# Kernel optimization log

Hardware: AMD Instinct MI355X
Metric: run time of the kernel (lower is better)

## Reference

```python
import math
import jax, jax.numpy as jnp
from jax import lax

D_MODEL = 1024
BATCH = 4
SEQ = 4096
DEPTH = 4
DEC_BATCH = 128
DEC_SEQ = 4
PAST_LEN = 2048
PAGE_SIZE = 128

N_MIXERS = 3
N_A = (DEPTH + 2) // 3
N_B = (DEPTH + 1) // 3
N_C = DEPTH // 3
DEEPNORM_ALPHA = (2 * DEPTH) ** 0.25
DEEPNORM_BETA = (8 * DEPTH) ** -0.25
LN_EPS = 1e-5
NORM_EPS = 1e-6
D_FF = 2816
PLE_DIM = 256
A_CHUNK = 128
A_INNER = 2 * D_MODEL
A_GROUPS = 16
A_GROUP_DIM = A_INNER // A_GROUPS
GDN_H = 8
GDN_DK = D_MODEL // GDN_H
GDN_DV = D_MODEL // GDN_H
GDN_WK = GDN_H * GDN_DK
GDN_WV = GDN_H * GDN_DV
GDN_QKV = 2 * GDN_WK + GDN_WV
GDN_PROJ = GDN_QKV + GDN_WV + 2 * GDN_H
GDN_CONV = 4
GDN_CHUNK = 64
NSA_H = 16
NSA_DH = D_MODEL // NSA_H
NSA_G = 4
NSA_HG = NSA_H // NSA_G
NSA_L_CMP = 32
NSA_L_SLC = 64
NSA_CMP_PER_SLC = NSA_L_SLC // NSA_L_CMP
NSA_N_SEL = 16
NSA_WINDOW = 512
NSA_WIN_QBLK = 128
NSA_SEL_ROWS = 128
NSA_CMP_HID = 256
NSA_Q = NSA_H * NSA_DH
NSA_KV = NSA_G * NSA_DH
NSA_PROJ = NSA_Q + 6 * NSA_KV + 3 * NSA_H
NSA_FORCE = 100.0
NEG_INF = -1e30
NUM_BUCKETS = 32
MAX_DISTANCE = 128


def layer_norm(x, g, b):
    xf = x.astype(jnp.float32)
    mu = xf.mean(-1, keepdims=True)
    var = jnp.square(xf - mu).mean(-1, keepdims=True)
    y = (xf - mu) * lax.rsqrt(var + LN_EPS) * g.astype(jnp.float32) + b.astype(jnp.float32)
    return y.astype(x.dtype)


def rms_norm(x, g):
    xf = x.astype(jnp.float32)
    return xf * lax.rsqrt(jnp.square(xf).mean(-1, keepdims=True) + NORM_EPS) * g.astype(jnp.float32)


def l2_normalize(x):
    xf = x.astype(jnp.float32)
    return (xf * lax.rsqrt(jnp.square(xf).sum(-1, keepdims=True) + NORM_EPS)).astype(x.dtype)


def post_norm(x, y, g, b):
    return layer_norm(DEEPNORM_ALPHA * x + y, g, b)


def swiglu(x, w_up, w_down):
    a, b = jnp.split(x @ w_up, 2, axis=-1)
    return (jax.nn.silu(a) * b) @ w_down


def masked_softmax(logits, mask, axis=-1):
    p = jax.nn.softmax(jnp.where(mask, logits, NEG_INF), axis=axis)
    return jnp.where(mask, p, 0.0)


def t5_bucket(dist):
    n = jnp.maximum(dist, 0)
    max_exact = NUM_BUCKETS // 2
    nf = jnp.maximum(n, 1).astype(jnp.float32)
    large = max_exact + (jnp.log(nf / max_exact) / math.log(MAX_DISTANCE / max_exact)
                         * (NUM_BUCKETS - max_exact)).astype(jnp.int32)
    large = jnp.minimum(large, NUM_BUCKETS - 1)
    return jnp.where(n < max_exact, n, large)


def t5_bias(tab, dist):
    return tab.astype(jnp.float32)[t5_bucket(dist)]


def chunk_mlp_mixer(x, w_in, ln_g, ln_b, w_s, b_s, w_out):
    B, T, _ = x.shape
    h = jax.nn.gelu(x @ w_in)
    u, v = h[..., :A_INNER], h[..., A_INNER:]
    v = layer_norm(v, ln_g, ln_b)
    n_chunks = -(-T // A_CHUNK)
    vb = jnp.pad(v, ((0, 0), (0, n_chunks * A_CHUNK - T), (0, 0)))
    vb = vb.reshape(B, n_chunks, A_CHUNK, A_GROUPS, A_GROUP_DIM)
    causal = jnp.tril(jnp.ones((A_CHUNK, A_CHUNK), bool))
    w_causal = jnp.where(causal, w_s, 0.0)
    s = jnp.einsum('gts,bnsgd->bntgd', w_causal, vb) + b_s.T[:, :, None]
    s = s.reshape(B, n_chunks * A_CHUNK, A_INNER)[:, :T]
    return (u * s) @ w_out, v


def gated_delta_chunked(q, k, v, g, beta, s0):
    B, T, H, _ = q.shape
    DV = v.shape[-1]
    C = min(GDN_CHUNK, T)
    n = -(-T // C)
    pad = n * C - T

    def blocks(a):
        a = jnp.pad(a, [(0, 0), (0, pad)] + [(0, 0)] * (a.ndim - 2))
        a = a.reshape((B, n, C) + a.shape[2:])
        return jnp.moveaxis(a, (1, 3), (0, 2)).astype(jnp.float32)

    qc, kc, vc, gc, bc = blocks(q), blocks(k), blocks(v), blocks(g), blocks(beta)
    gcum = jnp.cumsum(gc, axis=-1)
    incl = jnp.tril(jnp.ones((C, C), bool))
    strict = jnp.tril(jnp.ones((C, C), bool), -1)
    diff = gcum[..., :, None] - gcum[..., None, :]
    decay = jnp.where(incl, jnp.exp(jnp.where(incl, diff, 0.0)), 0.0)
    kbeta = kc * bc[..., None]
    a_mat = jnp.where(strict, jnp.einsum('nbhid,nbhjd->nbhij', kbeta, kc) * decay, 0.0)
    eye = jnp.eye(C, dtype=jnp.float32)
    t_inv = lax.linalg.triangular_solve(a_mat + eye, jnp.broadcast_to(eye, a_mat.shape),
                                        left_side=True, lower=True, unit_diagonal=True)
    u = t_inv @ (vc * bc[..., None])
    w = t_inv @ (kbeta * jnp.exp(gcum)[..., None])
    qk = jnp.where(incl, jnp.einsum('nbhid,nbhjd->nbhij', qc, kc) * decay, 0.0)

    def step(s, inp):
        q_i, k_i, u_i, w_i, g_i, qk_i = inp
        v_new = u_i - w_i @ s
        o_i = (q_i * jnp.exp(g_i)[..., None]) @ s + qk_i @ v_new
        g_last = g_i[..., -1:]
        s = s * jnp.exp(g_last)[..., None] + jnp.einsum(
            'bhcd,bhce->bhde', k_i * jnp.exp(g_last - g_i)[..., None], v_new)
        return s, o_i

    s_final, o = lax.scan(step, s0.astype(jnp.float32), (qc, kc, u, w, gcum, qk))
    o = jnp.moveaxis(o, (0, 2), (1, 3)).reshape(B, n * C, H, DV)[:, :T]
    return o, s_final.astype(s0.dtype)


def gated_deltanet_mixer(x, conv_buf, s0, w_in, conv_w, a_log, dt_bias, norm_g, w_out):
    B, T, _ = x.shape
    proj = x @ w_in
    qkv = proj[..., :GDN_QKV]
    z = proj[..., GDN_QKV:GDN_QKV + GDN_WV]
    b_logit = proj[..., GDN_QKV + GDN_WV:GDN_QKV + GDN_WV + GDN_H]
    a_logit = proj[..., GDN_QKV + GDN_WV + GDN_H:]
    xc = jnp.concatenate([conv_buf.astype(qkv.dtype), qkv], axis=1)
    conv = xc[:, 0:T] * conv_w[0]
    for j in range(1, GDN_CONV):
        conv = conv + xc[:, j:j + T] * conv_w[j]
    qkv = jax.nn.silu(conv)
    new_buf = xc[:, -(GDN_CONV - 1):]
    q = l2_normalize(qkv[..., :GDN_WK].reshape(B, T, GDN_H, GDN_DK)) * (GDN_DK ** -0.5)
    k = l2_normalize(qkv[..., GDN_WK:2 * GDN_WK].reshape(B, T, GDN_H, GDN_DK))
    v = qkv[..., 2 * GDN_WK:].reshape(B, T, GDN_H, GDN_DV)
    beta = jax.nn.sigmoid(b_logit)
    g = -jnp.exp(a_log) * jax.nn.softplus(a_logit + dt_bias)
    o, s_new = gated_delta_chunked(q, k, v, g, beta, s0)
    o = rms_norm(o, norm_g) * jax.nn.silu(z.reshape(B, T, GDN_H, GDN_DV)).astype(jnp.float32)
    return o.astype(x.dtype).reshape(B, T, GDN_WV) @ w_out, new_buf, s_new


def nsa_compress(rows, pe, w1, w2):
    B, Tk, G, dh = rows.shape
    n_cmp = Tk // NSA_L_CMP
    blk = rows[:, :n_cmp * NSA_L_CMP].reshape(B, n_cmp, NSA_L_CMP, G, dh) + pe[:, None, :]
    flat = jnp.swapaxes(blk, 2, 3).reshape(B, n_cmp, G, NSA_L_CMP * dh)
    return jax.nn.gelu(flat @ w1) @ w2


def nsa_compressed_attn(q, q_pos, k_cmp, v_cmp, tab):
    B, T, H, dh = q.shape
    n_cmp = k_cmp.shape[1]
    qg = q.reshape(B, T, NSA_G, NSA_HG, dh)
    s = jnp.einsum('btghd,bngd->bghtn', qg, k_cmp).astype(jnp.float32) * (dh ** -0.5)
    blk_end = jnp.arange(n_cmp) * NSA_L_CMP + NSA_L_CMP - 1
    dist = q_pos[:, None] - blk_end[None, :]
    bias = t5_bias(tab, dist).reshape(T, n_cmp, NSA_G, NSA_HG).transpose(2, 3, 0, 1)
    p = masked_softmax(s + bias, dist >= 0)
    o = jnp.einsum('bghtn,bngd->btghd', p.astype(v_cmp.dtype), v_cmp).reshape(B, T, H, dh)
    return o, p


def nsa_select_blocks(p_cmp, q_pos, n_keys):
    n_slc = -(-n_keys // NSA_L_SLC)
    ps = p_cmp.sum(axis=2)
    ps = jnp.pad(ps, ((0, 0), (0, 0), (0, 0), (0, n_slc * NSA_CMP_PER_SLC - ps.shape[-1])))
    ps = ps.reshape(ps.shape[:3] + (n_slc, NSA_CMP_PER_SLC)).sum(-1)
    j = jnp.arange(n_slc)[None, :]
    jq = (q_pos // NSA_L_SLC)[:, None]
    forced = (j == 0) | (j == jq) | (j == jq - 1)
    score = jnp.where(forced, NSA_FORCE, jnp.where(j > jq, -1.0, ps))
    _, idx = lax.top_k(score, min(NSA_N_SEL, n_slc))
    return idx


def nsa_selected_attn(q, q_pos, k_slc, v_slc, blk_idx, tab):
    B, T, H, dh = q.shape
    Tk = k_slc.shape[1]
    n_slc = -(-Tk // NSA_L_SLC)
    n_sel = blk_idx.shape[-1]

    def to_blocks(a):
        a = jnp.pad(a, ((0, 0), (0, n_slc * NSA_L_SLC - Tk), (0, 0), (0, 0)))
        return a.reshape(B, n_slc, NSA_L_SLC, NSA_G, dh).transpose(0, 3, 1, 2, 4)

    kb, vb = to_blocks(k_slc), to_blocks(v_slc)
    N = B * T
    n_steps = -(-N // NSA_SEL_ROWS)
# ... rest of the reference not shown
```

## Files before the change

kernel.hip:

```cpp
#include <hip/hip_runtime.h>
#include <cstdio>
#include <cstdint>
namespace pg8 {
#define PG8_LAS __attribute__((address_space(3)))
typedef unsigned short bf16_t;
typedef short bf16x8 __attribute__((ext_vector_type(8)));
typedef float f32x4 __attribute__((ext_vector_type(4)));
typedef unsigned u32x4 __attribute__((ext_vector_type(4)));
constexpr int BM = 256, BK = 64, HALF = 128, HTB = HALF * BK * 2  , STAGE_BYTES = 8 * HTB, NXCD = 8, WGM = 8;

__host__ __device__ __forceinline__ int lds_byte(int r, int c) { const int st = (r >> 4) * 2 + (c >> 5), rr = r & 15, cc = c & 31, ob = rr * 64 + cc * 2; return st * 1024 + (ob ^ (((ob >> 9) & 1) << 5)); }
__host__ __device__ __forceinline__ void stage_rc(int b, int& R, int& C) { const int st = b / 1024, sb = b % 1024, swz = sb ^ (((sb >> 9) & 1) << 5); R = (st >> 1) * 16 + swz / 64; C = (st & 1) * 32 + (swz % 64) / 2; }
__host__ __device__ __forceinline__ int perm32(int rho) { const int n = rho >> 4, i = rho & 15; return 8 * (i >> 2) + 4 * n + (i & 3); }

struct Unit { int pm, pn; };
struct Gemm { const bf16_t* A; const bf16_t* Bt; int M, N, K; };

struct StaticOrder {
    int nM, nN, nwg, G, c;
    __host__ __device__ void init(int M, int N, int G_, int c_) { nM = M / BM; nN = N / BM; nwg = nM * nN; G = G_; c = c_; }
    __host__ __device__ bool next(int i, Unit& u) const {
        const long L = (long)i * G + c; if (L >= nwg) return false;
        int wgid = (int)L; { const int q = nwg / NXCD, r = nwg % NXCD, xcd = wgid % NXCD, off = wgid / NXCD; wgid = (xcd < r ? xcd * (q + 1) : r * (q + 1) + (xcd - r) * q) + off; }
        const int nig = WGM * nN, gid = wgid / nig, fm = gid * WGM, gsz = (nM - fm) < WGM ? (nM - fm) : WGM;
        u.pm = fm + ((wgid % nig) % gsz); u.pn = (wgid % nig) / gsz; return true;
    }
    __device__ __forceinline__ void a_ready(const Unit&) const {}
    __device__ __forceinline__ void done(const Unit&) const {}
};

__device__ __forceinline__ unsigned cvt_pk_bf16(float lo, float hi) { unsigned r; asm volatile("v_cvt_pk_bf16_f32 %0, %1, %2" : "=v"(r) : "v"(lo), "v"(hi)); return r; }
typedef unsigned u32x2 __attribute__((ext_vector_type(2)));
__device__ __forceinline__ float fast_sigmoid(float x) { return __frcp_rn(1.0f + __expf(-x)); }
__device__ __forceinline__ float silu_f(float x) { return x * fast_sigmoid(x); }
__device__ __forceinline__ float gelu_tanh_f(float x) { const float y = 1.5957691216057308f * (x + 0.044715f * x * x * x); return x * fast_sigmoid(y); }
__device__ __forceinline__ u32x2 pack4(f32x4 v) { u32x2 w; w.x = cvt_pk_bf16(v[0], v[1]); w.y = cvt_pk_bf16(v[2], v[3]); return w; }

struct EpiGate {
    static constexpr bool PERM = false, AFTER_DRAIN = false;
    bf16_t* H; int ldh;
    __device__ __forceinline__ void operator()(const f32x4 (&acc)[2][2][4][2], const Unit& u, int wr, int wc, int fr, int fq) const {
        const int row0 = u.pm * BM + wr * 64 + fr, col0 = u.pn * HALF + wc * 32 + 4 * fq;
#pragma unroll
        for (int ai = 0; ai < 2; ++ai)
#pragma unroll
            for (int m = 0; m < 4; ++m) { bf16_t* rowp = H + (size_t)(row0 + ai * HALF + m * 16) * ldh + col0;
#pragma unroll
                for (int n = 0; n < 2; ++n) { const f32x4 a = acc[ai][0][m][n], b = acc[ai][1][m][n]; f32x4 h;
#pragma unroll
                    for (int j = 0; j < 4; ++j) h[j] = silu_f(a[j]) * b[j];
                    *(u32x2*)(rowp + n * 16) = pack4(h); } }
    }
};
struct EpiResid {
    static constexpr bool PERM = false, AFTER_DRAIN = false;
    const float* X; float* PRE; float alpha, s;
    __device__ __forceinline__ void operator()(const f32x4 (&acc)[2][2][4][2], const Unit& u, int wr, int wc, int fr, int fq) const {
        const int row0 = u.pm * BM + wr * 64 + fr, col0 = u.pn * BM + wc * 32 + 4 * fq;
// ... 46 lines not shown
    __device__ __forceinline__ void operator()(const f32x4 (&acc)[2][2][4][2], const Unit& u, int wr, int wc, int fr, int fq) const {
        const int row0 = u.pm * BM + wr * 64 + fr; const bool isu = u.pn < 8; const int col0 = (isu ? u.pn : u.pn - 8) * BM + wc * 32 + 4 * fq;
#pragma unroll
        for (int ai = 0; ai < 2; ++ai)
#pragma unroll
            for (int m = 0; m < 4; ++m) { const size_t off = (size_t)(row0 + ai * HALF + m * 16) * 2048 + col0;
#pragma unroll
                for (int bj = 0; bj < 2; ++bj)
#pragma unroll
                    for (int n = 0; n < 2; ++n) { const f32x4 a = acc[ai][bj][m][n]; f32x4 y;
#pragma unroll
                        for (int j = 0; j < 4; ++j) y[j] = gelu_tanh_f(a[j]);
                        if (isu) *(u32x2*)(U + off + bj * HALF + n * 16) = pack4(y); else *(f32x4*)(V + off + bj * HALF + n * 16) = y; } }
    }
};
struct EpiCmp {
    static constexpr bool PERM = false, AFTER_DRAIN = false;
    bf16_t* HC;
    __device__ __forceinline__ void operator()(const f32x4 (&acc)[2][2][4][2], const Unit& u, int wr, int wc, int fr, int fq) const {
        const int row0 = u.pm * BM + wr * 64 + fr, col0 = u.pn * BM + wc * 32 + 4 * fq;
#pragma unroll
        for (int ai = 0; ai < 2; ++ai)
#pragma unroll
            for (int m = 0; m < 4; ++m) { bf16_t* rowp = HC + (size_t)(row0 + ai * HALF + m * 16) * 256 + col0;
#pragma unroll
                for (int bj = 0; bj < 2; ++bj)
#pragma unroll
                    for (int n = 0; n < 2; ++n) { const f32x4 a = acc[ai][bj][m][n]; f32x4 y;
#pragma unroll
                        for (int j = 0; j < 4; ++j) y[j] = gelu_tanh_f(a[j]);
                        *(u32x2*)(rowp + bj * HALF + n * 16) = pack4(y); } }
    }
};
template <class Epi, class Sched, bool ALIGN_EPI = false, bool SP2 = false>
__device__ __forceinline__ void gemm_phase(PG8_LAS unsigned char* lds, const Gemm g, const Sched& S, const Epi& E) {
    const int tid = threadIdx.x, wid = __builtin_amdgcn_readfirstlane(tid >> 6), lane = tid & 63, wr = wid >> 2, wc = wid & 3, fr = lane & 15, fq = lane >> 4;
    const int K = g.K, nt = K / BK;
    unsigned voffA[2], voffB[2];
#pragma unroll
    for (int i = 0; i < 2; ++i) { int R, C; stage_rc(tid * 16 + i * 8192, R, C); const int Rb = Epi::PERM ? ((R & ~31) + perm32(R & 31)) : R;
        voffA[i] = (unsigned)(R * K + C) * 2u; voffB[i] = (unsigned)(Rb * K + C) * 2u; }
    const size_t kstep = (size_t)(BK * 2);
    const size_t hstep = (size_t)HALF * K * 2;
    const size_t tstep = 2 * hstep;
    const unsigned ldsw = (unsigned)wid * 1024u;
    const int aoff = lds_byte(wr * 64 + fr, fq * 8), boff = lds_byte(wc * 32 + fr, fq * 8);
#define PG8_SA(b, h) (((b) * 2 + (h)) * HTB)
#define PG8_SB(b, h) ((4 + (b) * 2 + (h)) * HTB)
#define PG8_STAGE(bufoff, gbase, voff) do { _Pragma("unroll") for (int _i = 0; _i < 2; ++_i) \
        __builtin_amdgcn_global_load_lds((const unsigned*)((const char*)(gbase) + (voff)[_i]), (PG8_LAS unsigned*)(lds + (bufoff) + ldsw + _i * 8192), 16, 0, 0); } while (0)
#define PG8_LDA(dst, b, h) do { _Pragma("unroll") for (int m = 0; m < 4; ++m) _Pragma("unroll") for (int k = 0; k < 2; ++k) dst[m][k] = *(const PG8_LAS bf16x8*)(lds + PG8_SA(b, h) + aoff + m * 2048 + k * 1024); } while (0)
#define PG8_LDB(dst, b, h) do { _Pragma("unroll") for (int n = 0; n < 2; ++n) _Pragma("unroll") for (int k = 0; k < 2; ++k) dst[n][k] = *(const PG8_LAS bf16x8*)(lds + PG8_SB(b, h) + boff + n * 2048 + k * 1024); } while (0)
#define PG8_MMA(ai, bj, At, Bt) do { __builtin_amdgcn_s_setprio(1); _Pragma("unroll") for (int m = 0; m < 4; ++m) _Pragma("unroll") for (int n = 0; n < 2; ++n) _Pragma("unroll") for (int k = 0; k < 2; ++k) \
        acc[ai][bj][m][n] = __builtin_amdgcn_mfma_f32_16x16x32_bf16(Bt[n][k], At[m][k], acc[ai][bj][m][n], 0, 0, 0); __builtin_amdgcn_s_setprio(0); } while (0)
#define PG8_WAIT_V(n) asm volatile("s_waitcnt vmcnt(" #n ")" ::: "memory")
#define PG8_WAIT_L(n) asm volatile("s_waitcnt lgkmcnt(" #n ")" ::: "memory")
#define PG8_BAR __builtin_amdgcn_s_barrier()
#define PG8_SCHED __builtin_amdgcn_sched_barrier(0)
    Unit cur, nxt; int ui = 0;
    if (!S.next(0, cur)) return;
    f32x4 acc[2][2][4][2];
#pragma unroll
    for (int a = 0; a < 2; ++a)
#pragma unroll
        for (int b = 0; b < 2; ++b)
#pragma unroll
            for (int m = 0; m < 4; ++m)
#pragma unroll
                for (int n = 0; n < 2; ++n) acc[a][b][m][n] = (f32x4){0.f, 0.f, 0.f, 0.f};
    bf16x8 At[4][2], B0[2][2], B1[2][2];
    const char* cA = (const char*)g.A + (size_t)cur.pm * tstep; const char* cB = (const char*)g.Bt + (size_t)cur.pn * tstep;
    S.a_ready(cur);
    if constexpr (SP2) {
        PG8_STAGE(PG8_SB(0, 0), cB, voffB); PG8_STAGE(PG8_SB(0, 1), cB + hstep, voffB); PG8_STAGE(PG8_SA(0, 0), cA, voffA); PG8_STAGE(PG8_SA(0, 1), cA + hstep, voffA);
        if (wr == 1) PG8_BAR;
        PG8_WAIT_V(2); PG8_BAR;
        PG8_STAGE(PG8_SB(1, 0), cB + kstep, voffB); PG8_STAGE(PG8_SA(1, 0), cA + kstep, voffA); PG8_STAGE(PG8_SB(1, 1), cB + hstep + kstep, voffB);
        PG8_WAIT_V(6); PG8_BAR;
    } else {
        PG8_STAGE(PG8_SB(0, 0), cB, voffB); PG8_STAGE(PG8_SA(0, 0), cA, voffA); PG8_STAGE(PG8_SB(0, 1), cB + hstep, voffB); PG8_STAGE(PG8_SA(0, 1), cA + hstep, voffA);
        if (wr == 1) PG8_BAR;
        PG8_WAIT_V(4); PG8_BAR;
        PG8_STAGE(PG8_SB(1, 0), cB + kstep, voffB); PG8_STAGE(PG8_SA(1, 0), cA + kstep, voffA); PG8_STAGE(PG8_SB(1, 1), cB + hstep + kstep, voffB);
        PG8_WAIT_V(6); PG8_BAR;
    }
    for (;;) {
        const bool has_next = S.next(ui + 1, nxt);
        const char* nA = has_next ? (const char*)g.A + (size_t)nxt.pm * tstep : cA; const char* nB = has_next ? (const char*)g.Bt + (size_t)nxt.pn * tstep : cB;
        for (int t = 0; t < nt; t += 2) {
            const bool last = (t == nt - 2);
            const char* a1 = cA + (size_t)(t + 1) * kstep;
            const char* a2 = last ? nA : cA + (size_t)(t + 2) * kstep; const char* b2 = last ? nB : cB + (size_t)(t + 2) * kstep;
            const char* a3 = a2 + kstep; const char* b3 = b2 + kstep;
            if (last && has_next) S.a_ready(nxt);
            if constexpr (SP2) {
            PG8_LDB(B0, 0, 0); PG8_LDB(B1, 0, 1); PG8_SCHED; PG8_LDA(At, 0, 0); PG8_STAGE(PG8_SA(1, 1), a1 + hstep, voffA);
            PG8_WAIT_V(8); PG8_WAIT_L(0); PG8_BAR; PG8_MMA(0, 0, At, B0); PG8_MMA(0, 1, At, B1); PG8_BAR; PG8_SCHED;
            PG8_LDA(At, 0, 1); PG8_STAGE(PG8_SB(0, 0), b2, voffB); PG8_STAGE(PG8_SB(0, 1), b2 + hstep, voffB); PG8_STAGE(PG8_SA(0, 0), a2, voffA);
            PG8_WAIT_V(8); PG8_WAIT_L(0); PG8_BAR; PG8_MMA(1, 0, At, B0); PG8_MMA(1, 1, At, B1); PG8_BAR; PG8_SCHED;
            PG8_LDB(B0, 1, 0); PG8_LDB(B1, 1, 1); PG8_SCHED; PG8_LDA(At, 1, 0); PG8_STAGE(PG8_SA(0, 1), a2 + hstep, voffA);
            PG8_WAIT_V(8); PG8_WAIT_L(0); PG8_BAR; PG8_MMA(0, 0, At, B0); PG8_MMA(0, 1, At, B1); PG8_BAR; PG8_SCHED;
            PG8_LDA(At, 1, 1); PG8_STAGE(PG8_SB(1, 0), b3, voffB); PG8_STAGE(PG8_SB(1, 1), b3 + hstep, voffB); PG8_STAGE(PG8_SA(1, 0), a3, voffA);
            PG8_WAIT_V(8); PG8_WAIT_L(0); PG8_BAR; PG8_MMA(1, 0, At, B0); PG8_MMA(1, 1, At, B1); PG8_BAR; PG8_SCHED;
            } else {
            PG8_LDB(B0, 0, 0); PG8_SCHED; PG8_LDA(At, 0, 0); PG8_STAGE(PG8_SA(1, 1), a1 + hstep, voffA);
            PG8_WAIT_L(8); PG8_BAR; PG8_WAIT_L(0); PG8_MMA(0, 0, At, B0); PG8_BAR; PG8_SCHED;
            PG8_LDB(B1, 0, 1); PG8_STAGE(PG8_SB(0, 0), b2, voffB);
            PG8_BAR; PG8_WAIT_L(0); PG8_MMA(0, 1, At, B1); PG8_BAR;
            PG8_LDA(At, 0, 1); PG8_STAGE(PG8_SA(0, 0), a2, voffA);
            PG8_BAR; PG8_WAIT_L(0); PG8_MMA(1, 0, At, B0); PG8_BAR; PG8_SCHED;
            PG8_STAGE(PG8_SB(0, 1), b2 + hstep, voffB);
            PG8_WAIT_V(6); PG8_BAR; PG8_MMA(1, 1, At, B1); PG8_BAR;
            PG8_LDB(B0, 1, 0); PG8_SCHED; PG8_LDA(At, 1, 0); PG8_STAGE(PG8_SA(0, 1), a2 + hstep, voffA);
            PG8_WAIT_L(8); PG8_BAR; PG8_WAIT_L(0); PG8_MMA(0, 0, At, B0); PG8_BAR; PG8_SCHED;
            PG8_LDB(B1, 1, 1); PG8_STAGE(PG8_SB(1, 0), b3, voffB);
            PG8_BAR; PG8_WAIT_L(0); PG8_MMA(0, 1, At, B1); PG8_BAR;
            PG8_LDA(At, 1, 1); PG8_STAGE(PG8_SA(1, 0), a3, voffA);
            PG8_BAR; PG8_WAIT_L(0); PG8_MMA(1, 0, At, B0); PG8_BAR; PG8_SCHED;
            PG8_STAGE(PG8_SB(1, 1), b3 + hstep, voffB);
            PG8_WAIT_V(6); PG8_BAR; PG8_MMA(1, 1, At, B1); PG8_BAR;
            }
// ... 18 lines not shown
    if constexpr (Epi::AFTER_DRAIN) { E.fused(acc, cur, wr, wc, fr, fq, lds, wid, lane); S.done(cur); }
#undef PG8_SA
#undef PG8_SB
#undef PG8_STAGE
#undef PG8_LDA
#undef PG8_LDB
#undef PG8_MMA
#undef PG8_WAIT_V
#undef PG8_WAIT_L
#undef PG8_BAR
#undef PG8_SCHED
}
}
constexpr int NWAVES = 8;
constexpr int MP = 16384, MS = 512, M = 16896, D = 1024, DFF = 2816, PLE = 256, SEQ = 4096, NB = 4, DB = 128, DSQ = 4;
constexpr int NBIN = 4352, NBIN_REAL = 4112, NCIN = 2816, NCIN_REAL = 2608;
constexpr int CMP_ROWS = 34816;
constexpr float ALPHA = 1.681792830507429f, LN_EPS = 1e-5f, NORM_EPS = 1e-6f;
constexpr size_t O_YP = 0, O_YS = 16777216, O_AV = 17301504, O_GSP = 19398656, O_GCP = 19922944, O_GSS = 19959808, O_GCS = 36737024,
                 O_KVP = 37916672, O_WINP = 54693888, O_KVS = 55742464, O_WINS = 56266752, O_END = 56528896;
constexpr size_t CTL_BYTES = 1u << 20;
constexpr size_t SZ_WUP = (size_t)5632 * 1024 * 2, SZ_WDN = (size_t)1024 * 2816 * 2, SZ_WG = (size_t)1024 * 1024 * 2, SZ_WP = (size_t)1024 * 256 * 2,
                 SZ_WAIN = (size_t)4096 * 1024 * 2, SZ_WAOUT = (size_t)1024 * 2048 * 2, SZ_WBIN = (size_t)NBIN * 1024 * 2, SZ_WCIN = (size_t)NCIN * 1024 * 2, SZ_WC1 = (size_t)256 * 2048 * 2;
constexpr size_t WS_WUP = CTL_BYTES, WS_WDN = WS_WUP + 8 * SZ_WUP, WS_WG = WS_WDN + 8 * SZ_WDN, WS_WP = WS_WG + 4 * SZ_WG, WS_WAIN = WS_WP + 4 * SZ_WP, WS_WAOUT = WS_WAIN + 2 * SZ_WAIN,
                 WS_WBIN = WS_WAOUT + 2 * SZ_WAOUT, WS_WBOUT = WS_WBIN + SZ_WBIN, WS_WCIN = WS_WBOUT + SZ_WG, WS_WCOUT = WS_WCIN + SZ_WCIN, WS_WC1 = WS_WCOUT + SZ_WG;
constexpr size_t WS_WSM = WS_WC1 + 2 * SZ_WC1;
constexpr size_t WS_X = WS_WSM + (size_t)2 * 16 * 128 * 128 * 2;
constexpr size_t WS_XN = WS_X + (size_t)M * 1024 * 4;
constexpr size_t WS_XNB = WS_XN + (size_t)M * 1024 * 2;
constexpr size_t WS_PRE = WS_XNB + (size_t)M * 1024 * 2;
constexpr size_t WS_H = WS_PRE + (size_t)M * 1024 * 4;
constexpr size_t WS_PBF = WS_H + (size_t)M * 2816 * 2;
constexpr size_t WS_PP = WS_PBF + (size_t)4 * M * 256 * 2;
constexpr size_t WS_MIX = WS_PP + (size_t)4 * M * 1024 * 4;
constexpr size_t WA_U = WS_MIX, WA_V = WA_U + (size_t)M * 2048 * 2, WA_US = WA_V + (size_t)M * 2048 * 4, WA_ST = WA_US + (size_t)M * 2048 * 2, WA_END = WA_ST + (size_t)M * 8;
constexpr size_t GUNITS = 2048;
constexpr size_t WB_PROJ = WS_MIX, WB_W = WB_PROJ + (size_t)M * NBIN * 4, WB_U = WB_W + GUNITS * 64 * 128 * 4, WB_QG = WB_U + GUNITS * 64 * 128 * 4, WB_KD = WB_QG + GUNITS * 64 * 128 * 4,
                 WB_QK = WB_KD + GUNITS * 64 * 128 * 4, WB_EG = WB_QK + GUNITS * 64 * 64 * 4, WB_O = WB_EG + 65536, WB_OG = WB_O + (size_t)M * 1024 * 4, WB_END = WB_OG + (size_t)M * 1024 * 2;
constexpr size_t WC_PROJ = WS_MIX, WC_ACMP = WC_PROJ + (size_t)M * NCIN * 4, WC_HC = WC_ACMP + (size_t)2 * CMP_ROWS * 2048 * 2, WC_KCV = WC_HC + (size_t)2 * CMP_ROWS * 256 * 2,
                 WC_OA = WC_KCV + (size_t)2 * CMP_ROWS * 64 * 4, WC_KSB = WC_OA + (size_t)M * 1024 * 2, WC_VST = WC_KSB + (size_t)16 * SEQ * 64 * 2, WC_KWB = WC_VST + (size_t)16 * SEQ * 64 * 2, WC_VWT = WC_KWB + (size_t)16 * SEQ * 64 * 2,
                 WC_KCB = WC_VWT + (size_t)16 * SEQ * 64 * 2, WC_VCT = WC_KCB + (size_t)16 * 128 * 64 * 2, WC_END = WC_VCT + (size_t)16 * 128 * 64 * 2;
constexpr size_t WS_END = (WB_END > WC_END ? (WB_END > WA_END ? WB_END : WA_END) : (WC_END > WA_END ? WC_END : WA_END));
static_assert(WS_X % 256 == 0 && WS_MIX % 256 == 0 && WB_W % 256 == 0 && WC_ACMP % 256 == 0, "alignment");
constexpr int CW_TMO = 0, CW_BAR = 4096;
constexpr int LDS_BYTES = 147456, MISC_OFF = LDS_BYTES - 512;

#define GAS __attribute__((address_space(1)))
#define LAS __attribute__((address_space(3)))
typedef unsigned short bf16;
typedef float f32x4 __attribute__((ext_vector_type(4)));
typedef float f32x2 __attribute__((ext_vector_type(2)));
typedef unsigned u32x2 __attribute__((ext_vector_type(2)));
typedef unsigned u32x4 __attribute__((ext_vector_type(4)));
#define LDS_WAIT() asm volatile("s_waitcnt lgkmcnt(0)" ::: "memory")
__device__ __forceinline__ unsigned f2bf(float f) { unsigned u = __builtin_bit_cast(unsigned, f); return (u + 0x7fffu + ((u >> 16) & 1u)) >> 16; }
typedef __bf16 hwbf16x2_t __attribute__((ext_vector_type(2)));
__device__ __forceinline__ unsigned pk2(float lo, float hi) { const f32x2 v = {lo, hi}; const hwbf16x2_t b = __builtin_convertvector(v, hwbf16x2_t); return __builtin_bit_cast(unsigned, b); }
__device__ __forceinline__ float bf2f(bf16 b) { return __builtin_bit_cast(float, ((unsigned)b) << 16); }
__device__ __forceinline__ float wave_sum(float v) {
#pragma unroll
    for (int o = 1; o < 64; o <<= 1) v += __shfl_xor(v, o);
    return v;
}
__device__ __forceinline__ float wave_max(float v) {
#pragma unroll
    for (int o = 1; o < 64; o <<= 1) v = fmaxf(v, __shfl_xor(v, o));
    return v;
// ... 98 lines not shown
    constexpr int IT_UP = 16 * 176, IT_DN = 44 * 32, IT_G = 16 * 32, IT_P = 4 * 32, IT_AIN = 16 * 128, IT_AOUT = 32 * 32, IT_BIN = 16 * 129, IT_CIN = 16 * 82, IT_C1 = 32 * 8;
    constexpr int NIT = 8 * IT_UP + 8 * IT_DN + 4 * IT_G + 4 * IT_P + 2 * IT_AIN + 2 * IT_AOUT + IT_BIN + IT_G + IT_CIN + IT_G + 2 * IT_C1;
    for (int it = c.gw; it < NIT; it += c.NGW) {
        int r = it, mi;
        if (r < 8 * IT_UP) { mi = r / IT_UP; tr_item(c.in[I_WUP] + (size_t)mi * 1024 * 5632, 1024, 5632, WSB(WS_WUP + mi * SZ_WUP), 1, scr, r - mi * IT_UP, c.lane); continue; } r -= 8 * IT_UP;
        if (r < 8 * IT_DN) { mi = r / IT_DN; tr_item(c.in[I_WDN] + (size_t)mi * 2816 * 1024, 2816, 1024, WSB(WS_WDN + mi * SZ_WDN), 0, scr, r - mi * IT_DN, c.lane); continue; } r -= 8 * IT_DN;
        if (r < 4 * IT_G) { mi = r / IT_G; tr_item(c.in[I_WG] + (size_t)mi * 1024 * 1024, 1024, 1024, WSB(WS_WG + mi * SZ_WG), 0, scr, r - mi * IT_G, c.lane); continue; } r -= 4 * IT_G;
        if (r < 4 * IT_P) { mi = r / IT_P; tr_item(c.in[I_WPJ] + (size_t)mi * 256 * 1024, 256, 1024, WSB(WS_WP + mi * SZ_WP), 0, scr, r - mi * IT_P, c.lane); continue; } r -= 4 * IT_P;
        if (r < 2 * IT_AIN) { mi = r / IT_AIN; tr_item(c.in[I_AWIN] + (size_t)mi * 1024 * 4096, 1024, 4096, WSB(WS_WAIN + mi * SZ_WAIN), 0, scr, r - mi * IT_AIN, c.lane); continue; } r -= 2 * IT_AIN;
        if (r < 2 * IT_AOUT) { mi = r / IT_AOUT; tr_item(c.in[I_AWOUT] + (size_t)mi * 2048 * 1024, 2048, 1024, WSB(WS_WAOUT + mi * SZ_WAOUT), 0, scr, r - mi * IT_AOUT, c.lane); continue; } r -= 2 * IT_AOUT;
        if (r < IT_BIN) { tr_item(c.in[I_BWIN], 1024, NBIN_REAL, WSB(WS_WBIN), 0, scr, r, c.lane); continue; } r -= IT_BIN;
        if (r < IT_G) { tr_item(c.in[I_BWOUT], 1024, 1024, WSB(WS_WBOUT), 0, scr, r, c.lane); continue; } r -= IT_G;
        if (r < IT_CIN) { tr_item(c.in[I_CWIN_W], 1024, NCIN_REAL, WSB(WS_WCIN), 0, scr, r, c.lane); continue; } r -= IT_CIN;
        if (r < IT_G) { tr_item(c.in[I_CWOUT], 1024, 1024, WSB(WS_WCOUT), 0, scr, r, c.lane); continue; } r -= IT_G;
        mi = r / IT_C1; tr_item(c.in[I_CW1] + (size_t)mi * 2048 * 256, 2048, 256, WSB(WS_WC1 + mi * SZ_WC1), 0, scr, r - mi * IT_C1, c.lane);
    }
    for (int i4 = c.gw * 64 + c.lane; i4 < 2 * 16 * 128 * 128 / 4; i4 += c.NGW * 64) { const int t = (i4 >> 5) & 127, s0 = (i4 & 31) * 4; const f32x4 w = *((const f32x4*)c.in[I_AWS] + i4);
        u32x2 o; o.x = pk2(s0 <= t ? w.x : 0.f, s0 + 1 <= t ? w.y : 0.f); o.y = pk2(s0 + 2 <= t ? w.z : 0.f, s0 + 3 <= t ? w.w : 0.f); *((u32x2*)WSB(WS_WSM) + i4) = o; }
    for (int r = c.gw; r < (NBIN - NBIN_REAL) + (NCIN - NCIN_REAL); r += c.NGW) {
        bf16* row = r < (NBIN - NBIN_REAL) ? WSB(WS_WBIN) + (size_t)(NBIN_REAL + r) * 1024 : WSB(WS_WCIN) + (size_t)(NCIN_REAL + r - (NBIN - NBIN_REAL)) * 1024;
        const u32x4 z = {0u, 0u, 0u, 0u}; *(u32x4*)(row + c.lane * 8) = z; *(u32x4*)(row + 512 + c.lane * 8) = z; }
    for (int row = c.gw; row < M; row += c.NGW) {
        const float* src = row < MP ? c.in[I_XP] + (size_t)row * 1024 : c.in[I_XS] + (size_t)(row - MP) * 1024;
        float* xd = WSF(WS_X) + (size_t)row * 1024; bf16* xn = WSB(WS_XNB) + (size_t)row * 1024;
#pragma unroll
        for (int j = 0; j < 4; ++j) { const f32x4 v = *((const f32x4*)src + c.lane + 64 * j); *((f32x4*)xd + c.lane + 64 * j) = v; u32x2 w; w.x = pk2(v.x, v.y); w.y = pk2(v.z, v.w); *((u32x2*)xn + c.lane + 64 * j) = w; }
    }
    for (int r = c.gw; r < 4 * M; r += c.NGW) {
        const int l = r / M, row = r - l * M;
        const float* src = row < MP ? c.in[I_PP] + ((size_t)l * MP + row) * 256 : c.in[I_PS] + ((size_t)l * MS + (row - MP)) * 256;
        const f32x4 v = *((const f32x4*)src + c.lane); u32x2 w; w.x = pk2(v.x, v.y); w.y = pk2(v.z, v.w); *((u32x2*)(WSB(WS_PBF) + (size_t)r * 256) + c.lane) = w;
    }
}
__device__ __forceinline__ void ln_phase(const Ctx& c, const float* g, const float* b) {
    f32x4 gv[4], bv[4];
#pragma unroll
    for (int j = 0; j < 4; ++j) { gv[j] = *((const f32x4*)g + c.lane + 64 * j); bv[j] = *((const f32x4*)b + c.lane + 64 * j); }
    for (int row = c.gw; row < M; row += c.NGW) {
        const f32x4* p = (const f32x4*)(WSF(WS_PRE) + (size_t)row * 1024) + c.lane;
        f32x4 v[4]; float s = 0.f;
#pragma unroll
        for (int j = 0; j < 4; ++j) { v[j] = p[64 * j]; s += (v[j].x + v[j].y) + (v[j].z + v[j].w); }
        const float mean = wave_sum(s) * (1.f / 1024.f); float s2 = 0.f;
#pragma unroll
        for (int j = 0; j < 4; ++j) { v[j] = v[j] - mean; s2 += (v[j].x * v[j].x + v[j].y * v[j].y) + (v[j].z * v[j].z + v[j].w * v[j].w); }
        const float rstd = 1.f / sqrtf(wave_sum(s2) * (1.f / 1024.f) + LN_EPS);
        float* xd = WSF(WS_X) + (size_t)row * 1024; bf16* xn = WSB(WS_XN) + (size_t)row * 1024;
#pragma unroll
        for (int j = 0; j < 4; ++j) { const f32x4 y = v[j] * rstd * gv[j] + bv[j]; *((f32x4*)xd + c.lane + 64 * j) = y; u32x2 w; w.x = pk2(y.x, y.y); w.y = pk2(y.z, y.w); *((u32x2*)xn + c.lane + 64 * j) = w; }
    }
}
__device__ __forceinline__ void a_stats_phase(const Ctx& c, int ia) {
    const float* lg = c.in[I_ALNG] + ia * 2048; const float* lb = c.in[I_ALNB] + ia * 2048;
    for (int row = c.gw; row < M; row += c.NGW) {
        const f32x4* p = (const f32x4*)(WSF(WA_V) + (size_t)row * 2048) + c.lane;
        f32x4 v[8]; float s = 0.f;
#pragma unroll
        for (int j = 0; j < 8; ++j) { v[j] = p[64 * j]; s += (v[j].x + v[j].y) + (v[j].z + v[j].w); }
        const float mean = wave_sum(s) * (1.f / 2048.f); float s2 = 0.f;
#pragma unroll
        for (int j = 0; j < 8; ++j) { v[j] = v[j] - mean; s2 += (v[j].x * v[j].x + v[j].y * v[j].y) + (v[j].z * v[j].z + v[j].w * v[j].w); }
        const float rstd = 1.f / sqrtf(wave_sum(s2) * (1.f / 2048.f) + LN_EPS);
        if (c.lane == 0) { WSF(WA_ST)[2 * row] = mean; WSF(WA_ST)[2 * row + 1] = rstd; }
        if (row >= MP) { float* o = c.out + O_AV + ((size_t)ia * MS + (row - MP)) * 2048;
#pragma unroll
            for (int j = 0; j < 8; ++j) { const f32x4 gg = *((const f32x4*)lg + c.lane + 64 * j), bb = *((const f32x4*)lb + c.lane + 64 * j); *((f32x4*)o + c.lane + 64 * j) = v[j] * rstd * gg + bb; } }
    }
}
__device__ __forceinline__ void a_sgu_phase(const Ctx& c, int ia) {
    const float* ws = c.in[I_AWS] + (size_t)ia * 16 * 128 * 128; const float* bs = c.in[I_ABS] + ia * 16 * 128; const bf16* wsm = WSB(WS_WSM) + (size_t)ia * 16 * 128 * 128;
    const float* lg = c.in[I_ALNG] + ia * 2048; const float* lb = c.in[I_ALNB] + ia * 2048;
    const float* V = WSF(WA_V); const float* ST = WSF(WA_ST); const bf16* U = WSB(WA_U); bf16* US = WSB(WA_US);
    for (int unit = blockIdx.x; unit < 2048 + DB; unit += c.G) {
        if (unit < 2048) {
            LAS bf16* vt = (LAS bf16*)c.lds; asm volatile("" : "+v"(vt));
// ... 580 lines not shown
    if (slot == 8) return false;
    if (s != 1) return false;
    if (kind == 0) return slot <= 2; if (kind == 1) return slot <= 3; return true;
}

#ifndef PROBE
#define PROBE 0
#endif
#define TW(cls, ...) do { __VA_ARGS__; if (PROBE == (cls)) { __VA_ARGS__; } } while (0)
#define IN(k) (lo <= (k) && (k) < hi)
#define SEAM(k) do { if (IN(k) && (k) + 1 < hi) xcd_barrier(bar); } while (0)
template <int L, int S> __device__ __forceinline__ void run_sub(const Ctx& c, const XcdBarrier& bar, const int lo, const int hi) {
    constexpr int kind = (L == 1) ? 1 : (L == 2 ? 2 : 0), ia = (L == 3) ? 1 : 0, base = 2 + (3 * L + S) * PH_PER_SUB;
    LAS unsigned char* ring = c.lds;
    if (IN(base)) {
        if constexpr (S != 1) { constexpr int j = S >> 1; pg8::Gemm g{S == 0 ? WSB(WS_XNB) : WSB(WS_XN), WSB(WS_WUP + (size_t)(2 * L + j) * SZ_WUP), M, 5632, 1024}; pg8::StaticOrder So; So.init(M, 5632, c.G, (int)blockIdx.x);
            pg8::EpiGate E{WSB(WS_H), DFF}; TW(1, pg8::gemm_phase<pg8::EpiGate, pg8::StaticOrder, true, true>(ring, g, So, E)); }
        else if constexpr (kind == 0) { pg8::Gemm g{WSB(WS_XN), WSB(WS_WAIN + (size_t)ia * SZ_WAIN), M, 4096, 1024}; pg8::StaticOrder So; So.init(M, 4096, c.G, (int)blockIdx.x);
            pg8::EpiAin E{WSB(WA_U), WSF(WA_V)}; TW(1, pg8::gemm_phase<pg8::EpiAin, pg8::StaticOrder, true, true>(ring, g, So, E)); }
        else { constexpr int N = kind == 1 ? NBIN : NCIN; pg8::Gemm g{WSB(WS_XN), kind == 1 ? WSB(WS_WBIN) : WSB(WS_WCIN), M, N, 1024}; pg8::StaticOrder So; So.init(M, N, c.G, (int)blockIdx.x);
            pg8::EpiF32 E{WSF(WS_MIX), N}; TW(1, pg8::gemm_phase<pg8::EpiF32, pg8::StaticOrder, true, true>(ring, g, So, E)); }
    } SEAM(base);
    if constexpr (S == 1) {
        if (IN(base + 1)) { if constexpr (kind == 0) TW(4, a_stats_phase(c, ia)); else if constexpr (kind == 1) TW(6, gdn_prep_phase(c)); else TW(9, nsa_prep_phase(c)); } SEAM(base + 1);
        if (IN(base + 2)) { if constexpr (kind == 0) TW(5, a_sgu_phase(c, ia)); else if constexpr (kind == 1) TW(7, gdn_scan_phase(c));
            else {
                { pg8::Gemm g{WSB(WC_ACMP), WSB(WS_WC1), CMP_ROWS, 256, 2048}; pg8::StaticOrder So; So.init(CMP_ROWS, 256, c.G, (int)blockIdx.x);
                  pg8::EpiCmp E{WSB(WC_HC)}; TW(1, pg8::gemm_phase<pg8::EpiCmp, pg8::StaticOrder, true, true>(ring, g, So, E)); }
                { pg8::Gemm g{WSB(WC_ACMP) + (size_t)CMP_ROWS * 2048, WSB(WS_WC1 + SZ_WC1), CMP_ROWS, 256, 2048}; pg8::StaticOrder So; So.init(CMP_ROWS, 256, c.G, (int)((blockIdx.x + 128u) % (unsigned)c.G));
                  pg8::EpiCmp E{WSB(WC_HC) + (size_t)CMP_ROWS * 256}; TW(1, pg8::gemm_phase<pg8::EpiCmp, pg8::StaticOrder, true, true>(ring, g, So, E)); } } } SEAM(base + 2);
        if constexpr (kind != 0) { if (IN(base + 3)) { if constexpr (kind == 1) TW(8, gdn_post_phase(c)); else TW(10, nsa_cmp2_phase(c)); } SEAM(base + 3); }
        if constexpr (kind == 2) { if (IN(base + 4)) TW(11, nsa_attn_prompt_phase(c)); TW(12, nsa_attn_phase(c, 65536)); SEAM(base + 4); }
    }
    if (IN(base + 5)) {
        const bf16* A; const bf16* Bt; int K; float sc;
        if constexpr (S != 1) { A = WSB(WS_H); Bt = WSB(WS_WDN + (size_t)(2 * L + (S >> 1)) * SZ_WDN); K = DFF; sc = 0.5f; }
        else if constexpr (kind == 0) { A = WSB(WA_US); Bt = WSB(WS_WAOUT + (size_t)ia * SZ_WAOUT); K = 2048; sc = 1.f; }
        else if constexpr (kind == 1) { A = WSB(WB_OG); Bt = WSB(WS_WBOUT); K = 1024; sc = 1.f; }
        else { A = WSB(WC_OA); Bt = WSB(WS_WCOUT); K = 1024; sc = 1.f; }
        pg8::Gemm g{A, Bt, M, 1024, K}; pg8::StaticOrder So; So.init(M, 1024, c.G, (int)blockIdx.x);
        pg8::EpiResid E{WSF(WS_X), WSF(WS_PRE), ALPHA, sc}; TW(1, pg8::gemm_phase<pg8::EpiResid, pg8::StaticOrder, true, true>(ring, g, So, E));
    } SEAM(base + 5);
    if (IN(base + 6)) { TW(3, ln_phase(c, c.in[I_LNG] + (size_t)(3 * L + S) * 1024, c.in[I_LNB] + (size_t)(3 * L + S) * 1024)); } SEAM(base + 6);
    if constexpr (S == 2) { if (IN(base + 7)) { pg8::Gemm g{WSB(WS_XN), WSB(WS_WG + (size_t)L * SZ_WG), M, 1024, 1024}; pg8::StaticOrder So; So.init(M, 1024, c.G, (int)blockIdx.x);
            pg8::EpiPle E{WSF(WS_X), WSF(WS_PP) + (size_t)L * M * 1024, WSB(WS_XNB), L == 3 ? c.out : nullptr}; pg8::gemm_phase<pg8::EpiPle, pg8::StaticOrder, true, true>(ring, g, So, E); } SEAM(base + 7); }
}
template <int l> __device__ __forceinline__ void ple_proj(const Ctx& c) {
    pg8::Gemm g{WSB(WS_PBF) + (size_t)l * M * 256, WSB(WS_WP + l * SZ_WP), M, 1024, 256}; pg8::StaticOrder So; So.init(M, 1024, c.G, (int)blockIdx.x);
    pg8::EpiF32 E{WSF(WS_PP) + (size_t)l * M * 1024, 1024}; TW(1, pg8::gemm_phase<pg8::EpiF32, pg8::StaticOrder, true, true>(c.lds, g, So, E));
}
__global__ void __launch_bounds__(NWAVES * 64, 2) fwd(Args args) {
    extern __shared__ __attribute__((aligned(16))) unsigned char lds_raw[];
    Ctx c; c.lds = (LAS unsigned char*)lds_raw; c.ws = args.ws; c.out = args.out; c.in = args.in;
    c.tid = threadIdx.x; c.lane = c.tid & 63; c.wave = __builtin_amdgcn_readfirstlane(c.tid >> 6); c.G = gridDim.x; c.gw = blockIdx.x * NWAVES + c.wave; c.NGW = c.G * NWAVES;
    volatile LAS unsigned* MISC = (volatile LAS unsigned*)(c.lds + MISC_OFF);
    for (int u = c.tid; u < 128; u += NWAVES * 64) MISC[u] = 0u;
    __syncthreads();
    unsigned* ctl = (unsigned*)c.ws;
    XcdBarrier bar = xcd_barrier_post(ctl + CW_BAR + args.bli * XCD_BAR_WORDS, MISC + 8);
    const int lo = args.ph_lo, hi = args.ph_hi;
    if (IN(0)) { TW(13, prologue_phase(c)); } SEAM(0);
    if (IN(1)) { ple_proj<0>(c); ple_proj<1>(c); ple_proj<2>(c); ple_proj<3>(c); } SEAM(1);
    run_sub<0, 0>(c, bar, lo, hi); run_sub<0, 1>(c, bar, lo, hi); run_sub<0, 2>(c, bar, lo, hi);
    run_sub<1, 0>(c, bar, lo, hi); run_sub<1, 1>(c, bar, lo, hi); run_sub<1, 2>(c, bar, lo, hi);
    run_sub<2, 0>(c, bar, lo, hi); run_sub<2, 1>(c, bar, lo, hi); run_sub<2, 2>(c, bar, lo, hi);
    run_sub<3, 0>(c, bar, lo, hi); run_sub<3, 1>(c, bar, lo, hi); run_sub<3, 2>(c, bar, lo, hi);
}
#undef IN
#undef SEAM

#ifndef ONE_LAUNCH
#define ONE_LAUNCH 1
#endif
extern "C" void kernel_launch(void* const* d_in, const int* in_sizes, int n_in, void* d_out, int out_size, void* d_ws, size_t ws_size, hipStream_t stream) {
    static int grid = 0;
    if (grid == 0) {
// ... 22 lines not shown
```

Before: 7.495 ms.

## Split-K the decode-row output GEMMs into fp32 slabs reduced in layernorm

The residual output GEMM is split so prompt rows keep the fused residual epilogue, while the small decode-row block (MS rows) is computed with split-K over 256-wide K chunks. Each split writes an fp32 partial slab, and the following layernorm phase sums the slabs and applies alpha*x + sc*sum before normalising. This raises parallelism for the small-M decode GEMM, which otherwise yields only a few tiles per grid. The cost is extra workspace, extra fp32 slab traffic, and a reduction loop inside layernorm.

Result: faster. 7.170 ms (-4.3%).

```diff
diff --git a/kernel.hip b/kernel.hip
--- a/kernel.hip
+++ b/kernel.hip
@@ -13,8 +13,8 @@
 __host__ __device__ __forceinline__ void stage_rc(int b, int& R, int& C) { const int st = b / 1024, sb = b % 1024, swz = sb ^ (((sb >> 9) & 1) << 5); R = (st >> 1) * 16 + swz / 64; C = (st & 1) * 32 + (swz % 64) / 2; }
 __host__ __device__ __forceinline__ int perm32(int rho) { const int n = rho >> 4, i = rho & 15; return 8 * (i >> 2) + 4 * n + (i & 3); }
 
-struct Unit { int pm, pn; };
-struct Gemm { const bf16_t* A; const bf16_t* Bt; int M, N, K; };
+struct Unit { int pm, pn, ko; };
+struct Gemm { const bf16_t* A; const bf16_t* Bt; int M, N, K, ld; };
 
 struct StaticOrder {
     int nM, nN, nwg, G, c;
@@ -23,7 +23,7 @@
         const long L = (long)i * G + c; if (L >= nwg) return false;
         int wgid = (int)L; { const int q = nwg / NXCD, r = nwg % NXCD, xcd = wgid % NXCD, off = wgid / NXCD; wgid = (xcd < r ? xcd * (q + 1) : r * (q + 1) + (xcd - r) * q) + off; }
         const int nig = WGM * nN, gid = wgid / nig, fm = gid * WGM, gsz = (nM - fm) < WGM ? (nM - fm) : WGM;
-        u.pm = fm + ((wgid % nig) % gsz); u.pn = (wgid % nig) / gsz; return true;
+        u.pm = fm + ((wgid % nig) % gsz); u.pn = (wgid % nig) / gsz; u.ko = 0; return true;
     }
     __device__ __forceinline__ void a_ready(const Unit&) const {}
     __device__ __forceinline__ void done(const Unit&) const {}
@@ -136,16 +136,38 @@
                         *(u32x2*)(rowp + bj * HALF + n * 16) = pack4(y); } }
     }
 };
+
+struct SplitOrder {
+    int nM, nN, nsplit, ksplit, G, c;
+    __device__ __forceinline__ bool next(int i, Unit& u) const { const int L = i * G + c, nt = nM * nN; if (L >= nsplit * nt) return false; const int sp = L / nt, t = L - sp * nt; u.pm = t / nN; u.pn = t - u.pm * nN; u.ko = sp * ksplit; return true; }
+    __device__ __forceinline__ void a_ready(const Unit&) const {}
+    __device__ __forceinline__ void done(const Unit&) const {}
+};
+struct EpiSlab {
+    static constexpr bool PERM = false, AFTER_DRAIN = false;
+    float* S; int ksplit; size_t slab;
+    __device__ __forceinline__ void operator()(const f32x4 (&acc)[2][2][4][2], const Unit& u, int wr, int wc, int fr, int fq) const {
+        const int row0 = u.pm * BM + wr * 64 + fr, col0 = u.pn * BM + wc * 32 + 4 * fq; float* base = S + (size_t)(u.ko / ksplit) * slab;
+#pragma unroll
+        for (int ai = 0; ai < 2; ++ai)
+#pragma unroll
+            for (int m = 0; m < 4; ++m) { float* rowp = base + (size_t)(row0 + ai * HALF + m * 16) * 1024 + col0;
+#pragma unroll
+                for (int bj = 0; bj < 2; ++bj)
+#pragma unroll
+                    for (int n = 0; n < 2; ++n) *(f32x4*)(rowp + bj * HALF + n * 16) = acc[ai][bj][m][n]; }
+    }
+};
 template <class Epi, class Sched, bool ALIGN_EPI = false, bool SP2 = false>
 __device__ __forceinline__ void gemm_phase(PG8_LAS unsigned char* lds, const Gemm g, const Sched& S, const Epi& E) {
     const int tid = threadIdx.x, wid = __builtin_amdgcn_readfirstlane(tid >> 6), lane = tid & 63, wr = wid >> 2, wc = wid & 3, fr = lane & 15, fq = lane >> 4;
-    const int K = g.K, nt = K / BK;
+    const int K = g.K, LD = g.ld ? g.ld : g.K, nt = K / BK;
     unsigned voffA[2], voffB[2];
 #pragma unroll
     for (int i = 0; i < 2; ++i) { int R, C; stage_rc(tid * 16 + i * 8192, R, C); const int Rb = Epi::PERM ? ((R & ~31) + perm32(R & 31)) : R;
-        voffA[i] = (unsigned)(R * K + C) * 2u; voffB[i] = (unsigned)(Rb * K + C) * 2u; }
+        voffA[i] = (unsigned)(R * LD + C) * 2u; voffB[i] = (unsigned)(Rb * LD + C) * 2u; }
     const size_t kstep = (size_t)(BK * 2);
-    const size_t hstep = (size_t)HALF * K * 2;
+    const size_t hstep = (size_t)HALF * LD * 2;
     const size_t tstep = 2 * hstep;
     const unsigned ldsw = (unsigned)wid * 1024u;
     const int aoff = lds_byte(wr * 64 + fr, fq * 8), boff = lds_byte(wc * 32 + fr, fq * 8);
@@ -173,7 +195,7 @@
 #pragma unroll
                 for (int n = 0; n < 2; ++n) acc[a][b][m][n] = (f32x4){0.f, 0.f, 0.f, 0.f};
     bf16x8 At[4][2], B0[2][2], B1[2][2];
-    const char* cA = (const char*)g.A + (size_t)cur.pm * tstep; const char* cB = (const char*)g.Bt + (size_t)cur.pn * tstep;
+    const char* cA = (const char*)g.A + (size_t)cur.pm * tstep + (size_t)cur.ko * 2; const char* cB = (const char*)g.Bt + (size_t)cur.pn * tstep + (size_t)cur.ko * 2;
     S.a_ready(cur);
     if constexpr (SP2) {
         PG8_STAGE(PG8_SB(0, 0), cB, voffB); PG8_STAGE(PG8_SB(0, 1), cB + hstep, voffB); PG8_STAGE(PG8_SA(0, 0), cA, voffA); PG8_STAGE(PG8_SA(0, 1), cA + hstep, voffA);
@@ -190,7 +212,7 @@
     }
     for (;;) {
         const bool has_next = S.next(ui + 1, nxt);
-        const char* nA = has_next ? (const char*)g.A + (size_t)nxt.pm * tstep : cA; const char* nB = has_next ? (const char*)g.Bt + (size_t)nxt.pn * tstep : cB;
+        const char* nA = has_next ? (const char*)g.A + (size_t)nxt.pm * tstep + (size_t)nxt.ko * 2 : cA; const char* nB = has_next ? (const char*)g.Bt + (size_t)nxt.pn * tstep + (size_t)nxt.ko * 2 : cB;
         for (int t = 0; t < nt; t += 2) {
             const bool last = (t == nt - 2);
             const char* a1 = cA + (size_t)(t + 1) * kstep;
@@ -275,7 +297,8 @@
 constexpr size_t WS_H = WS_PRE + (size_t)M * 1024 * 4;
 constexpr size_t WS_PBF = WS_H + (size_t)M * 2816 * 2;
 constexpr size_t WS_PP = WS_PBF + (size_t)4 * M * 256 * 2;
-constexpr size_t WS_MIX = WS_PP + (size_t)4 * M * 1024 * 4;
+constexpr size_t WS_SLAB = WS_PP + (size_t)4 * M * 1024 * 4;
+constexpr size_t WS_MIX = WS_SLAB + (size_t)11 * MS * 1024 * 4;
 constexpr size_t WA_U = WS_MIX, WA_V = WA_U + (size_t)M * 2048 * 2, WA_US = WA_V + (size_t)M * 2048 * 4, WA_ST = WA_US + (size_t)M * 2048 * 2, WA_END = WA_ST + (size_t)M * 8;
 constexpr size_t GUNITS = 2048;
 constexpr size_t WB_PROJ = WS_MIX, WB_W = WB_PROJ + (size_t)M * NBIN * 4, WB_U = WB_W + GUNITS * 64 * 128 * 4, WB_QG = WB_U + GUNITS * 64 * 128 * 4, WB_KD = WB_QG + GUNITS * 64 * 128 * 4,
@@ -440,15 +463,23 @@
         const f32x4 v = *((const f32x4*)src + c.lane); u32x2 w; w.x = pk2(v.x, v.y); w.y = pk2(v.z, v.w); *((u32x2*)(WSB(WS_PBF) + (size_t)r * 256) + c.lane) = w;
     }
 }
-__device__ __forceinline__ void ln_phase(const Ctx& c, const float* g, const float* b) {
+__device__ __forceinline__ void ln_phase(const Ctx& c, const float* g, const float* b, const int nsplit, const float sc) {
     f32x4 gv[4], bv[4];
 #pragma unroll
     for (int j = 0; j < 4; ++j) { gv[j] = *((const f32x4*)g + c.lane + 64 * j); bv[j] = *((const f32x4*)b + c.lane + 64 * j); }
     for (int row = c.gw; row < M; row += c.NGW) {
         const f32x4* p = (const f32x4*)(WSF(WS_PRE) + (size_t)row * 1024) + c.lane;
         f32x4 v[4]; float s = 0.f;
-#pragma unroll
-        for (int j = 0; j < 4; ++j) { v[j] = p[64 * j]; s += (v[j].x + v[j].y) + (v[j].z + v[j].w); }
+        if (row < MP) {
+#pragma unroll
+            for (int j = 0; j < 4; ++j) v[j] = p[64 * j];
+        } else {
+            const f32x4* xq = (const f32x4*)(WSF(WS_X) + (size_t)row * 1024) + c.lane; const f32x4* sl = (const f32x4*)(WSF(WS_SLAB) + (size_t)(row - MP) * 1024) + c.lane;
+#pragma unroll
+            for (int j = 0; j < 4; ++j) { f32x4 a = {0.f, 0.f, 0.f, 0.f}; for (int k = 0; k < nsplit; ++k) a += sl[(size_t)k * (MS * 256) + 64 * j]; v[j] = xq[64 * j] * ALPHA + a * sc; }
+        }
+#pragma unroll
+        for (int j = 0; j < 4; ++j) s += (v[j].x + v[j].y) + (v[j].z + v[j].w);
         const float mean = wave_sum(s) * (1.f / 1024.f); float s2 = 0.f;
 #pragma unroll
         for (int j = 0; j < 4; ++j) { v[j] = v[j] - mean; s2 += (v[j].x * v[j].x + v[j].y * v[j].y) + (v[j].z * v[j].z + v[j].w * v[j].w); }
@@ -1095,16 +1126,19 @@
         if constexpr (kind != 0) { if (IN(base + 3)) { if constexpr (kind == 1) TW(8, gdn_post_phase(c)); else TW(10, nsa_cmp2_phase(c)); } SEAM(base + 3); }
         if constexpr (kind == 2) { if (IN(base + 4)) TW(11, nsa_attn_prompt_phase(c)); TW(12, nsa_attn_phase(c, 65536)); SEAM(base + 4); }
     }
+    constexpr int KOUT = (S != 1) ? DFF : (kind == 0 ? 2048 : 1024); constexpr float SCL = (S != 1) ? 0.5f : 1.f;
     if (IN(base + 5)) {
-        const bf16* A; const bf16* Bt; int K; float sc;
-        if constexpr (S != 1) { A = WSB(WS_H); Bt = WSB(WS_WDN + (size_t)(2 * L + (S >> 1)) * SZ_WDN); K = DFF; sc = 0.5f; }
-        else if constexpr (kind == 0) { A = WSB(WA_US); Bt = WSB(WS_WAOUT + (size_t)ia * SZ_WAOUT); K = 2048; sc = 1.f; }
-        else if constexpr (kind == 1) { A = WSB(WB_OG); Bt = WSB(WS_WBOUT); K = 1024; sc = 1.f; }
-        else { A = WSB(WC_OA); Bt = WSB(WS_WCOUT); K = 1024; sc = 1.f; }
-        pg8::Gemm g{A, Bt, M, 1024, K}; pg8::StaticOrder So; So.init(M, 1024, c.G, (int)blockIdx.x);
-        pg8::EpiResid E{WSF(WS_X), WSF(WS_PRE), ALPHA, sc}; TW(1, pg8::gemm_phase<pg8::EpiResid, pg8::StaticOrder, true, true>(ring, g, So, E));
+        const bf16* A; const bf16* Bt;
+        if constexpr (S != 1) { A = WSB(WS_H); Bt = WSB(WS_WDN + (size_t)(2 * L + (S >> 1)) * SZ_WDN); }
+        else if constexpr (kind == 0) { A = WSB(WA_US); Bt = WSB(WS_WAOUT + (size_t)ia * SZ_WAOUT); }
+        else if constexpr (kind == 1) { A = WSB(WB_OG); Bt = WSB(WS_WBOUT); }
+        else { A = WSB(WC_OA); Bt = WSB(WS_WCOUT); }
+        { pg8::Gemm g{A, Bt, MP, 1024, KOUT, KOUT}; pg8::StaticOrder So; So.init(MP, 1024, c.G, (int)blockIdx.x);
+          pg8::EpiResid E{WSF(WS_X), WSF(WS_PRE), ALPHA, SCL}; TW(1, pg8::gemm_phase<pg8::EpiResid, pg8::StaticOrder, true, true>(ring, g, So, E)); }
+        { pg8::Gemm g{A + (size_t)MP * KOUT, Bt, MS, 1024, 256, KOUT}; pg8::SplitOrder So{2, 4, KOUT / 256, 256, c.G, (int)blockIdx.x};
+          pg8::EpiSlab E{WSF(WS_SLAB), 256, (size_t)MS * 1024}; TW(1, pg8::gemm_phase<pg8::EpiSlab, pg8::SplitOrder, true, true>(ring, g, So, E)); }
     } SEAM(base + 5);
-    if (IN(base + 6)) { TW(3, ln_phase(c, c.in[I_LNG] + (size_t)(3 * L + S) * 1024, c.in[I_LNB] + (size_t)(3 * L + S) * 1024)); } SEAM(base + 6);
+    if (IN(base + 6)) { TW(3, ln_phase(c, c.in[I_LNG] + (size_t)(3 * L + S) * 1024, c.in[I_LNB] + (size_t)(3 * L + S) * 1024, KOUT / 256, SCL)); } SEAM(base + 6);
     if constexpr (S == 2) { if (IN(base + 7)) { pg8::Gemm g{WSB(WS_XN), WSB(WS_WG + (size_t)L * SZ_WG), M, 1024, 1024}; pg8::StaticOrder So; So.init(M, 1024, c.G, (int)blockIdx.x);
             pg8::EpiPle E{WSF(WS_X), WSF(WS_PP) + (size_t)L * M * 1024, WSB(WS_XNB), L == 3 ? c.out : nullptr}; pg8::gemm_phase<pg8::EpiPle, pg8::StaticOrder, true, true>(ring, g, So, E); } SEAM(base + 7); }
 }
```
